# Kernel tuning notes

Measured on AMD Instinct MI355X. Metric: run time of the kernel, lower is better.

## Reference

```python
"""Hybrid streaming encoder trunk, one inference step for two request groups sharing weights.

Layer i (i = 0..DEPTH-1) uses token mixer (i mod 2):
  even layers: forgetting attention (FoX), 12 heads x 64, per-head data-dependent forget gate
  odd layers : stick-breaking attention, 12 heads x 64, strictly causal, no softmax
In every layer a parallel group of 4 cross-attention heads (x 64) reads 256 memory tokens.
One combined input projection per layer yields [q|k|v|(forget logits)|q_mem]; the concatenated
head outputs (768 mixer + 256 memory = 1024) go through one output projection, then a residual add,
then a pre-RMSNorm SwiGLU FFN with residual add. A final RMSNorm ends the trunk.

Inputs:
  x_prompt (BATCH, SEQ, D_MODEL), x_sample (DEC_BATCH, DEC_SEQ, D_MODEL), mem_prompt (BATCH, 256, D_MODEL)
  cache_fox_k / cache_fox_v (N_FOX, DEC_BATCH, PAST_LEN, 12, 64), cache_fox_logf (N_FOX, DEC_BATCH, PAST_LEN, 12)
  cache_sb_k / cache_sb_v (N_SB, DEC_BATCH, PAST_LEN, 12, 64)
  cache_mem_k / cache_mem_v (DEPTH, DEC_BATCH, 256, 4, 64)
  weights: g_mix, w_in_fox, b_f, w_in_sb, g_mem, w_mem_kv, w_out, g_ffn, w_gate_up, w_down, g_final

Returns the tuple:
  y_prompt   (BATCH, SEQ, D_MODEL)
  y_sample   (DEC_BATCH, DEC_SEQ, D_MODEL)
  fox_k_p, fox_v_p (N_FOX, BATCH, SEQ, 12, 64); fox_logf_p (N_FOX, BATCH, SEQ, 12)
  sb_k_p, sb_v_p   (N_SB, BATCH, SEQ, 12, 64)
  mem_k_p, mem_v_p (DEPTH, BATCH, 256, 4, 64)
  fox_k_s, fox_v_s (N_FOX, DEC_BATCH, DEC_SEQ, 12, 64); fox_logf_s (N_FOX, DEC_BATCH, DEC_SEQ, 12)
  sb_k_s, sb_v_s   (N_SB, DEC_BATCH, DEC_SEQ, 12, 64)
"""
import jax, jax.numpy as jnp
from jax import lax

D_MODEL = 1024
BATCH = 8
SEQ = 2048
DEPTH = 4
DEC_BATCH = 8
DEC_SEQ = 64
PAST_LEN = 2048

Q_BLOCK = 128
HEAD_DIM = 64
N_HEADS = (3 * D_MODEL // 4) // HEAD_DIM
MIX_WIDTH = N_HEADS * HEAD_DIM
MEM_WIDTH = D_MODEL // 4
N_MEM_HEADS = MEM_WIDTH // HEAD_DIM
N_MEM = 256
D_FF = -(-8 * D_MODEL // (3 * 256)) * 256
N_FOX = (DEPTH + 1) // 2
N_SB = DEPTH // 2
FOX_IN = 3 * MIX_WIDTH + N_HEADS + MEM_WIDTH
SB_IN = 3 * MIX_WIDTH + MEM_WIDTH
EPS = 1e-6
SCALE = HEAD_DIM ** -0.5


def rmsnorm(x, g):
    xf = x.astype(jnp.float32)
    y = xf * lax.rsqrt(jnp.mean(xf * xf, axis=-1, keepdims=True) + EPS)
    return (y * g.astype(jnp.float32)).astype(x.dtype)


def to_blocks(a):
    b, t = a.shape[:2]
    return jnp.moveaxis(a.reshape((b, t // Q_BLOCK, Q_BLOCK) + a.shape[2:]), 1, 0)


def from_blocks(a):
    a = jnp.moveaxis(a, 0, 1)
    return a.reshape((a.shape[0], a.shape[1] * a.shape[2]) + a.shape[3:])


def fox_block(q, k, v, cq, ck, qpos, kpos):
    s = jnp.einsum('bqhd,bkhd->bhqk', q.astype(jnp.float32), k.astype(jnp.float32)) * SCALE
    s = s + jnp.transpose(cq, (0, 2, 1))[..., :, None] - jnp.transpose(ck, (0, 2, 1))[..., None, :]
    mask = kpos[None, :] <= qpos[:, None]
    p = jax.nn.softmax(jnp.where(mask, s, -jnp.inf), axis=-1)
    return jnp.einsum('bhqk,bkhd->bqhd', p.astype(v.dtype), v)


def sb_block(q, k, v, qpos, kpos):
    z = jnp.einsum('bqhd,bkhd->bhqk', q.astype(jnp.float32), k.astype(jnp.float32)) * SCALE
    mask = kpos[None, :] < qpos[:, None]
    u = jnp.where(mask, jax.nn.log_sigmoid(-z), 0.0)
    rest = lax.cumsum(u, axis=3, reverse=True) - u
    a = jnp.where(mask, jnp.exp(jax.nn.log_sigmoid(z) + rest), 0.0)
    return jnp.einsum('bhqk,bkhd->bqhd', a.astype(v.dtype), v)


def mem_attend(qm, mk, mv):
    s = jnp.einsum('bqhd,bmhd->bhqm', qm.astype(jnp.float32), mk.astype(jnp.float32)) * SCALE
    p = jax.nn.softmax(s, axis=-1)
    return jnp.einsum('bhqm,bmhd->bqhd', p.astype(mv.dtype), mv)


def heads(a, n):
    b, t = a.shape[:2]
    return a.reshape(b, t, n, HEAD_DIM)


def fox_mixer(hn, w_in, b_f, past):
    proj = hn @ w_in
    q, k, v, fg, qm = jnp.split(proj, [MIX_WIDTH, 2 * MIX_WIDTH, 3 * MIX_WIDTH, 3 * MIX_WIDTH + N_HEADS], axis=-1)
    q, k, v = heads(q, N_HEADS), heads(k, N_HEADS), heads(v, N_HEADS)
    logf = jax.nn.log_sigmoid((fg + b_f).astype(jnp.float32))
    t = hn.shape[1]
    if past is None:
        c = jnp.cumsum(logf, axis=1)
        pos = jnp.arange(t)
        def body(a):
            qb, cb, pb = a
            return fox_block(qb, k, v, cb, c, pb, pos)
        o = from_blocks(lax.map(body, (to_blocks(q), to_blocks(c), pos.reshape(-1, Q_BLOCK))))
    else:
        pk, pv, plf = past
        p_len = pk.shape[1]
        k_all = jnp.concatenate([pk.astype(k.dtype), k], axis=1)
        v_all = jnp.concatenate([pv.astype(v.dtype), v], axis=1)
        c_all = jnp.cumsum(jnp.concatenate([plf.astype(jnp.float32), logf], axis=1), axis=1)
        o = fox_block(q, k_all, v_all, c_all[:, p_len:], c_all, p_len + jnp.arange(t), jnp.arange(p_len + t))
    return o, heads(qm, N_MEM_HEADS), (k, v, logf)


def sb_mixer(hn, w_in, past):
    proj = hn @ w_in
    q, k, v, qm = jnp.split(proj, [MIX_WIDTH, 2 * MIX_WIDTH, 3 * MIX_WIDTH], axis=-1)
    q, k, v = heads(q, N_HEADS), heads(k, N_HEADS), heads(v, N_HEADS)
    t = hn.shape[1]
    if past is None:
        pos = jnp.arange(t)
        def body(a):
            qb, pb = a
            return sb_block(qb, k, v, pb, pos)
        o = from_blocks(lax.map(body, (to_blocks(q), pos.reshape(-1, Q_BLOCK))))
    else:
        pk, pv = past
        p_len = pk.shape[1]
        k_all = jnp.concatenate([pk.astype(k.dtype), k], axis=1)
        v_all = jnp.concatenate([pv.astype(v.dtype), v], axis=1)
        o = sb_block(q, k_all, v_all, p_len + jnp.arange(t), jnp.arange(p_len + t))
    return o, heads(qm, N_MEM_HEADS), (k, v)


def finish_layer(x, o_mix, qm, mk, mv, w_out, g_ffn, w_gate_up, w_down):
    b, t = x.shape[:2]
    o_mem = mem_attend(qm, mk, mv)
    o = jnp.concatenate([o_mix.reshape(b, t, MIX_WIDTH), o_mem.reshape(b, t, MEM_WIDTH)], axis=-1)
    x = x + o @ w_out
    gate, up = jnp.split(rmsnorm(x, g_ffn) @ w_gate_up, 2, axis=-1)
    return x + (jax.nn.silu(gate) * up) @ w_down


def setup_inputs(seed: int = 0) -> dict:
    key = jax.random.key(seed)
    ks = jax.random.split(key, 24)
    nrm = lambda k, shape, s=1.0: jax.random.normal(k, shape, jnp.float32) * s
    return {
        "x_prompt": nrm(ks[0], (BATCH, SEQ, D_MODEL)),
        "x_sample": nrm(ks[1], (DEC_BATCH, DEC_SEQ, D_MODEL)),
        "mem_prompt": nrm(ks[2], (BATCH, N_MEM, D_MODEL)),
        "cache_fox_k": nrm(ks[3], (N_FOX, DEC_BATCH, PAST_LEN, N_HEADS, HEAD_DIM)),
        "cache_fox_v": nrm(ks[4], (N_FOX, DEC_BATCH, PAST_LEN, N_HEADS, HEAD_DIM)),
        "cache_fox_logf": jax.nn.log_sigmoid(2.0 + nrm(ks[5], (N_FOX, DEC_BATCH, PAST_LEN, N_HEADS))),
        "cache_sb_k": nrm(ks[6], (N_SB, DEC_BATCH, PAST_LEN, N_HEADS, HEAD_DIM)),
        "cache_sb_v": nrm(ks[7], (N_SB, DEC_BATCH, PAST_LEN, N_HEADS, HEAD_DIM)),
        "cache_mem_k": nrm(ks[8], (DEPTH, DEC_BATCH, N_MEM, N_MEM_HEADS, HEAD_DIM)),
        "cache_mem_v": nrm(ks[9], (DEPTH, DEC_BATCH, N_MEM, N_MEM_HEADS, HEAD_DIM)),
        "g_mix": 1.0 + nrm(ks[10], (DEPTH, D_MODEL), 0.02),
        "w_in_fox": nrm(ks[11], (N_FOX, D_MODEL, FOX_IN), D_MODEL ** -0.5),
        "b_f": 2.0 + nrm(ks[12], (N_FOX, N_HEADS), 0.5),
        "w_in_sb": nrm(ks[13], (N_SB, D_MODEL, SB_IN), D_MODEL ** -0.5),
        "g_mem": 1.0 + nrm(ks[14], (DEPTH, D_MODEL), 0.02),
        "w_mem_kv": nrm(ks[15], (DEPTH, D_MODEL, 2 * MEM_WIDTH), D_MODEL ** -0.5),
        "w_out": nrm(ks[16], (DEPTH, MIX_WIDTH + MEM_WIDTH, D_MODEL), (MIX_WIDTH + MEM_WIDTH) ** -0.5),
        "g_ffn": 1.0 + nrm(ks[17], (DEPTH, D_MODEL), 0.02),
        "w_gate_up": nrm(ks[18], (DEPTH, D_MODEL, 2 * D_FF), D_MODEL ** -0.5),
        "w_down": nrm(ks[19], (DEPTH, D_FF, D_MODEL), D_FF ** -0.5),
        "g_final": 1.0 + nrm(ks[20], (D_MODEL,), 0.02),
    }


def reference(x_prompt, x_sample, mem_prompt, cache_fox_k, cache_fox_v, cache_fox_logf, cache_sb_k, cache_sb_v,
              cache_mem_k, cache_mem_v, g_mix, w_in_fox, b_f, w_in_sb, g_mem, w_mem_kv, w_out, g_ffn,
              w_gate_up, w_down, g_final):
    xp, xs = x_prompt, x_sample
    fk_p, fv_p, fl_p, sk_p, sv_p, mk_p_l, mv_p_l = [], [], [], [], [], [], []
    fk_s, fv_s, fl_s, sk_s, sv_s = [], [], [], [], []
    for i in range(DEPTH):
        j = i // 2
        mkv = rmsnorm(mem_prompt, g_mem[i]) @ w_mem_kv[i]
        mk_p, mv_p = jnp.split(mkv, 2, axis=-1)
        mk_p, mv_p = heads(mk_p, N_MEM_HEADS), heads(mv_p, N_MEM_HEADS)
        mk_p_l.append(mk_p)
        mv_p_l.append(mv_p)
        hp = rmsnorm(xp, g_mix[i])
        hs = rmsnorm(xs, g_mix[i])
        if i % 2 == 0:
            op, qmp, (k, v, lf) = fox_mixer(hp, w_in_fox[j], b_f[j], None)
            os_, qms, (k2, v2, lf2) = fox_mixer(hs, w_in_fox[j], b_f[j],
                                                (cache_fox_k[j], cache_fox_v[j], cache_fox_logf[j]))
            fk_p.append(k); fv_p.append(v); fl_p.append(lf)
            fk_s.append(k2); fv_s.append(v2); fl_s.append(lf2)
        else:
            op, qmp, (k, v) = sb_mixer(hp, w_in_sb[j], None)
            os_, qms, (k2, v2) = sb_mixer(hs, w_in_sb[j], (cache_sb_k[j], cache_sb_v[j]))
            sk_p.append(k); sv_p.append(v)
            sk_s.append(k2); sv_s.append(v2)
        xp = finish_layer(xp, op, qmp, mk_p, mv_p, w_out[i], g_ffn[i], w_gate_up[i], w_down[i])
        xs = finish_layer(xs, os_, qms, cache_mem_k[i].astype(xs.dtype), cache_mem_v[i].astype(xs.dtype),
                          w_out[i], g_ffn[i], w_gate_up[i], w_down[i])
    y_prompt = rmsnorm(xp, g_final)
    y_sample = rmsnorm(xs, g_final)
    return (y_prompt, y_sample,
            jnp.stack(fk_p), jnp.stack(fv_p), jnp.stack(fl_p), jnp.stack(sk_p), jnp.stack(sv_p),
            jnp.stack(mk_p_l), jnp.stack(mv_p_l),
            jnp.stack(fk_s), jnp.stack(fv_s), jnp.stack(fl_s), jnp.stack(sk_s), jnp.stack(sv_s))
```

## Files before the change

kernel.hip:

```cpp
#include <hip/hip_runtime.h>
#include <hip/hip_cooperative_groups.h>
#include <cstdio>
#include <cstdint>
namespace cg = cooperative_groups;

#ifndef ONE_LAUNCH
#define ONE_LAUNCH 1
#endif

#ifndef SP2V
#define SP2V true
#endif
#ifndef DUP
#define DUP 0
#endif
#ifndef NO_PIN
#define NO_PIN 0
#endif
#ifndef NO_ATT
#define NO_ATT 0
#endif
#ifndef NO_POUT
#define NO_POUT 0
#endif
// ... 366 lines not shown
                    *(u32x4*)(xb + off0 + (unsigned)((ai * 128 + m * 16) * DM + bj * 128)) = pack8(v0, v1);
                    ss += ((v0[0] * v0[0] + v0[1] * v0[1]) + (v0[2] * v0[2] + v0[3] * v0[3])) + ((v1[0] * v1[0] + v1[1] * v1[1]) + (v1[2] * v1[2] + v1[3] * v1[3]));
                }
                ss += __shfl_xor(ss, 16); ss += __shfl_xor(ss, 32);
                if (fq == 0) ssq_out[(size_t)row * 16 + u.pn * 4 + wc] = ss;
            }
    }
};

struct EpiGU {
    static constexpr bool PERM = true, AFTER_DRAIN = false;
    unsigned char* ws;
    __device__ __forceinline__ void operator()(const f32x4 (&acc)[2][2][4][2], const pg8::Unit& u, int wr, int wc, int fr_, int fq_) const {
        int fr = fr_, fq = fq_; asm volatile("" : "+v"(fr), "+v"(fq));
        const float* ssq = (const float*)(ws + WS_SSQB); bf16_t* act = (bf16_t*)(ws + WS_ACT);
        float rsv[2][4];
#pragma unroll
        for (int ai = 0; ai < 2; ++ai)
#pragma unroll
            for (int m = 0; m < 4; ++m) rsv[ai][m] = rstd16c(ssq, u.pm * 256 + ai * 128 + wr * 64 + m * 16 + fr, fq);
        asm volatile("" ::: "memory");
#pragma unroll
        for (int ai = 0; ai < 2; ++ai)
#pragma unroll
            for (int m = 0; m < 4; ++m) {
                const int row = u.pm * 256 + ai * 128 + wr * 64 + m * 16 + fr;
                const float rs = rsv[ai][m];
                f32x4 a2[2];
#pragma unroll
                for (int n = 0; n < 2; ++n) {
                    const f32x4 g = acc[ai][0][m][n] * rs, up = acc[ai][1][m][n] * rs;
#pragma unroll
                    for (int j = 0; j < 4; ++j) a2[n][j] = g[j] * __builtin_amdgcn_rcpf(1.f + __expf(-g[j])) * up[j];
                }
                *(u32x4*)(act + (size_t)row * DFF + u.pn * 128 + wc * 32 + fq * 8) = pack8(a2[0], a2[1]);
            }
    }
};

__device__ __forceinline__ float wave_sum(float v) {
#pragma unroll
    for (int o = 1; o < 64; o <<= 1) v += __shfl_xor(v, o);
    return v;
}
__device__ __forceinline__ void tr_item(const float* src, int ldw, const float* g, bf16_t* dst, int ldk, int nvalid, LAS float* scr, int lane) {
    const int nn = lane & 31;
    float tv[32];
#pragma unroll
    for (int i = 0; i < 32; ++i) { const int kk = 2 * i + (lane >> 5); tv[i] = (nn < nvalid) ? src[(size_t)kk * ldw + nn] : 0.f; }
#pragma unroll
    for (int i = 0; i < 32; ++i) { const int kk = 2 * i + (lane >> 5); float v = tv[i]; if (g) v *= g[kk]; scr[kk * 33 + nn] = v; }
    asm volatile("s_waitcnt lgkmcnt(0)" ::: "memory");
    const int c = lane & 7;
#pragma unroll
    for (int j = 0; j < 4; ++j) { const int n = (lane >> 3) + 8 * j; const LAS float* s = scr + (8 * c) * 33 + n;
        u32x4 o; o.x = cvt_pk_bf16(s[0 * 33], s[1 * 33]); o.y = cvt_pk_bf16(s[2 * 33], s[3 * 33]); o.z = cvt_pk_bf16(s[4 * 33], s[5 * 33]); o.w = cvt_pk_bf16(s[6 * 33], s[7 * 33]);
        *(u32x4*)(dst + (size_t)n * ldk + 8 * c) = o; }
    asm volatile("s_waitcnt lgkmcnt(0)" ::: "memory");
}

__device__ __forceinline__ void small_res_gemm(LAS unsigned char* lds, const bf16_t* A, const bf16_t* Bt, int K, bf16_t* xb, float* ssq, int tile) {
    int tid_ = threadIdx.x; asm volatile("" : "+v"(tid_));
    const int tid = tid_, lane = tid & 63, wid = tid >> 6, fr = lane & 15, fq = lane >> 4;
    const int rt = tile >> 3, ct = tile & 7, row0 = rt * 16, colb = ct * 128;
    const int ksl = K >> 3, nsteps = ksl >> 5;
    const bf16_t* ap = A + (size_t)(row0 + fr) * K + wid * ksl + fq * 8; const bf16_t* bp = Bt + (size_t)(colb + fr) * K + wid * ksl + fq * 8;
    f32x4 acc[8];
#pragma unroll
    for (int n = 0; n < 8; ++n) acc[n] = (f32x4){0.f, 0.f, 0.f, 0.f};
    for (int s0 = 0; s0 < nsteps; s0 += 4) {
        bf16x8 a[4], b[4][8];
#pragma unroll
        for (int i = 0; i < 4; ++i) if (s0 + i < nsteps) { a[i] = *(const bf16x8*)(ap + (s0 + i) * 32);
#pragma unroll
            for (int n = 0; n < 8; ++n) b[i][n] = *(const bf16x8*)(bp + (size_t)n * 16 * K + (s0 + i) * 32); }
#pragma unroll
        for (int i = 0; i < 4; ++i) if (s0 + i < nsteps) {
#pragma unroll
            for (int n = 0; n < 8; ++n) acc[n] = __builtin_amdgcn_mfma_f32_16x16x32_bf16(a[i], b[i][n], acc[n], 0, 0, 0); }
    }
    LAS f32x4* part = (LAS f32x4*)lds;
    LAS float* red = (LAS float*)(lds + 65536);
#pragma unroll
    for (int n = 0; n < 8; ++n) part[(wid * 8 + n) * 64 + lane] = acc[n];
    __syncthreads();
    f32x4 tot = part[wid * 64 + lane];
#pragma unroll
    for (int w = 1; w < 8; ++w) tot += part[(w * 8 + wid) * 64 + lane];
    const int col0 = colb + wid * 16;
    float ssp[4];
#pragma unroll
    for (int j = 0; j < 4; ++j) { const size_t o = (size_t)(row0 + fq * 4 + j) * DM + col0 + fr; const float v = __uint_as_float((unsigned)xb[o] << 16) + tot[j]; xb[o] = f2bf(v); ssp[j] = v * v; }
#pragma unroll
    for (int j = 0; j < 4; ++j) { ssp[j] += __shfl_xor(ssp[j], 1); ssp[j] += __shfl_xor(ssp[j], 2); ssp[j] += __shfl_xor(ssp[j], 4); ssp[j] += __shfl_xor(ssp[j], 8); }
    if (fr == 0) {
#pragma unroll
        for (int j = 0; j < 4; ++j) red[wid * 16 + fq * 4 + j] = ssp[j];
    }
    __syncthreads();
    if (tid < 16) { float t = 0.f;
#pragma unroll
        for (int w = 0; w < 8; ++w) t += red[w * 16 + tid];
        ssq[(size_t)(row0 + tid) * 16 + ct] = t;
        if (ct == 0) { *(f32x4*)(ssq + (size_t)(row0 + tid) * 16 + 8) = (f32x4){0.f, 0.f, 0.f, 0.f}; *(f32x4*)(ssq + (size_t)(row0 + tid) * 16 + 12) = (f32x4){0.f, 0.f, 0.f, 0.f}; } }
    __syncthreads();
}

constexpr int KPITCH = 144, VPITCH = 192;
constexpr int A_KS = 0, A_VS = 2 * 64 * KPITCH, A_C2 = A_VS + 2 * 64 * VPITCH, A_SCAN = A_C2 + 2560 * 4, A_UNIT = A_SCAN + 64, A_FLAG = A_UNIT + 64, A_END = A_FLAG + 64;
constexpr float THR_SB = 32.f, THR_FOX = 40.f;
__device__ __forceinline__ int crow(int i, int h) { return (i & 3) + 8 * (i >> 2) + 4 * h; }

__device__ __forceinline__ void fox_cumsum(LAS float* c2, LAS float* scan, const float* A, int split, const float* B, int n) {
    int tid_ = threadIdx.x; asm volatile("" : "+v"(tid_));
    const int tid = tid_, lane = tid & 63, wid = tid >> 6;
    float v[5]; float s = 0.f; const int t0 = tid * 5;
#pragma unroll
    for (int e = 0; e < 5; ++e) { const int t = t0 + e; float x = 0.f; if (t < n) x = (t < split) ? A[(size_t)t * NH] : B[(size_t)(t - split) * NH]; s += x; v[e] = s; }
    float w = s;
#pragma unroll
    for (int off = 1; off < 64; off <<= 1) { const float y = __shfl_up(w, off); if (lane >= off) w += y; }
    if (lane == 63) scan[wid] = w;
    __syncthreads();
    float base = w - s;
    for (int k = 0; k < wid; ++k) base += scan[k];
#pragma unroll
    for (int e = 0; e < 5; ++e) { const int t = t0 + e; if (t < n) c2[t] = (base + v[e]) * LOG2E; }
    __syncthreads();
}

typedef short v4i16_t __attribute__((ext_vector_type(4)));
__device__ __forceinline__ s16x4 vtr(const LAS unsigned char* p) { return __builtin_bit_cast(s16x4, __builtin_amdgcn_ds_read_tr16_b64_v4i16((LAS v4i16_t*)p)); }
template <bool SB>
__device__ __forceinline__ void att_tile(const LAS unsigned char* ks, const LAS unsigned char* vs, int kt, const LAS float* c2, int h, int r, const bf16x8 (&qf)[4], bool needmask, int qpos,
                                         float& mrun, float& lrun, float& Rc, f32x16& o0, f32x16& o1) {
            const int kv0 = 64 * kt;
            f32x16 p0, p1;
            if (!SB && c2) {
#pragma unroll
                for (int g = 0; g < 4; ++g) { const f32x4 ca = *(const LAS f32x4*)(c2 + kv0 + 8 * g + 4 * h), cb = *(const LAS f32x4*)(c2 + kv0 + 32 + 8 * g + 4 * h);
#pragma unroll
                    for (int e = 0; e < 4; ++e) { p0[4 * g + e] = -ca[e]; p1[4 * g + e] = -cb[e]; } }
            } else {
#pragma unroll
                for (int i = 0; i < 16; ++i) { p0[i] = 0.f; p1[i] = 0.f; }
            }
#pragma unroll
            for (int s = 0; s < 4; ++s) {
                const bf16x8 a0 = *(const LAS bf16x8*)(ks + r * KPITCH + 32 * s + 16 * h);
                const bf16x8 a1 = *(const LAS bf16x8*)(ks + (32 + r) * KPITCH + 32 * s + 16 * h);
                p0 = __builtin_amdgcn_mfma_f32_32x32x16_bf16(a0, qf[s], p0, 0, 0, 0);
                p1 = __builtin_amdgcn_mfma_f32_32x32x16_bf16(a1, qf[s], p1, 0, 0, 0);
            }
            const LAS unsigned char* vtb = vs + (4 * h + ((r & 15) >> 2)) * VPITCH + (r >> 4) * 32 + (r & 3) * 8;
            s16x4 vlo0[4], vhi0[4], vlo1[4], vhi1[4];
#pragma unroll
            for (int ps = 0; ps < 4; ++ps) {
                vlo0[ps] = vtr(vtb + (16 * ps) * VPITCH); vhi0[ps] = vtr(vtb + (16 * ps + 8) * VPITCH);
                vlo1[ps] = vtr(vtb + (16 * ps) * VPITCH + 64); vhi1[ps] = vtr(vtb + (16 * ps + 8) * VPITCH + 64);
            }
            __builtin_amdgcn_sched_barrier(0);
            if constexpr (!SB) {
                if (needmask) {
#pragma unroll
                    for (int i = 0; i < 16; ++i) { const int kv = kv0 + crow(i, h); if (kv > qpos) p0[i] = -1e30f; if (kv + 32 > qpos) p1[i] = -1e30f; }
                }
                float tm = fmaxf(p0[0], p1[0]);
#pragma unroll
                for (int i = 1; i < 16; ++i) tm = fmaxf(tm, fmaxf(p0[i], p1[i]));
                tm = fmaxf(tm, __shfl_xor(tm, 32));
                const float mnew = fmaxf(mrun, tm);
                {
                    const float alpha = __builtin_amdgcn_exp2f(mrun - mnew); mrun = mnew; lrun *= alpha;
#pragma unroll
                    for (int i = 0; i < 16; ++i) { o0[i] *= alpha; o1[i] *= alpha; }
                }
                float rsum = 0.f;
#pragma unroll
                for (int i = 0; i < 16; ++i) { p0[i] = __builtin_amdgcn_exp2f(p0[i] - mrun); p1[i] = __builtin_amdgcn_exp2f(p1[i] - mrun); rsum += p0[i] + p1[i]; }
                lrun += rsum;
            } else {
                f32x16 B0, B1;
#pragma unroll
                for (int i = 0; i < 16; ++i) {
                    const float e0 = __builtin_amdgcn_exp2f(fminf(p0[i], 80.f)), e1 = __builtin_amdgcn_exp2f(fminf(p1[i], 80.f));
                    float m0 = __builtin_amdgcn_rcpf(1.f + e0), m1 = __builtin_amdgcn_rcpf(1.f + e1);
                    float b0 = e0 * m0, b1 = e1 * m1;
                    if (needmask) { const int kv = kv0 + crow(i, h); if (kv >= qpos) { m0 = 1.f; b0 = 0.f; } if (kv + 32 >= qpos) { m1 = 1.f; b1 = 0.f; } }
                    p0[i] = m0; p1[i] = m1; B0[i] = b0; B1[i] = b1;
                }
                float T[8], To[8];
#pragma unroll
                for (int g = 0; g < 4; ++g) { T[g] = (p0[4 * g] * p0[4 * g + 1]) * (p0[4 * g + 2] * p0[4 * g + 3]); T[4 + g] = (p1[4 * g] * p1[4 * g + 1]) * (p1[4 * g + 2] * p1[4 * g + 3]); }
#pragma unroll
                for (int k = 0; k < 8; ++k) To[k] = __shfl_xor(T[k], 32);
                float rc = Rc;
#pragma unroll
                for (int k = 7; k >= 0; --k) {
                    const float w3 = rc * (h == 0 ? To[k] : 1.f);
                    const int g = k & 3;
                    if (k >= 4) { const float w2 = w3 * p1[4 * g + 3], w1 = w2 * p1[4 * g + 2], w0 = w1 * p1[4 * g + 1];
                        p1[4 * g + 3] = B1[4 * g + 3] * w3; p1[4 * g + 2] = B1[4 * g + 2] * w2; p1[4 * g + 1] = B1[4 * g + 1] * w1; p1[4 * g] = B1[4 * g] * w0; }
                    else { const float w2 = w3 * p0[4 * g + 3], w1 = w2 * p0[4 * g + 2], w0 = w1 * p0[4 * g + 1];
                        p0[4 * g + 3] = B0[4 * g + 3] * w3; p0[4 * g + 2] = B0[4 * g + 2] * w2; p0[4 * g + 1] = B0[4 * g + 1] * w1; p0[4 * g] = B0[4 * g] * w0; }
                    rc *= T[k] * To[k];
                }
                Rc = rc;
            }
            bf16x8 pf[4];
            { u32x4 w;
              w.x = cvt_pk_bf16(p0[0], p0[1]); w.y = cvt_pk_bf16(p0[2], p0[3]); w.z = cvt_pk_bf16(p0[4], p0[5]); w.w = cvt_pk_bf16(p0[6], p0[7]); pf[0] = __builtin_bit_cast(bf16x8, w);
              w.x = cvt_pk_bf16(p0[8], p0[9]); w.y = cvt_pk_bf16(p0[10], p0[11]); w.z = cvt_pk_bf16(p0[12], p0[13]); w.w = cvt_pk_bf16(p0[14], p0[15]); pf[1] = __builtin_bit_cast(bf16x8, w);
              w.x = cvt_pk_bf16(p1[0], p1[1]); w.y = cvt_pk_bf16(p1[2], p1[3]); w.z = cvt_pk_bf16(p1[4], p1[5]); w.w = cvt_pk_bf16(p1[6], p1[7]); pf[2] = __builtin_bit_cast(bf16x8, w);
              w.x = cvt_pk_bf16(p1[8], p1[9]); w.y = cvt_pk_bf16(p1[10], p1[11]); w.z = cvt_pk_bf16(p1[12], p1[13]); w.w = cvt_pk_bf16(p1[14], p1[15]); pf[3] = __builtin_bit_cast(bf16x8, w); }
#pragma unroll
            for (int ps = 0; ps < 4; ++ps) {
                const s16x4 lo0 = vlo0[ps], hi0 = vhi0[ps], lo1 = vlo1[ps], hi1 = vhi1[ps];
                const bf16x8 va0 = (bf16x8){lo0[0], lo0[1], lo0[2], lo0[3], hi0[0], hi0[1], hi0[2], hi0[3]};
                const bf16x8 va1 = (bf16x8){lo1[0], lo1[1], lo1[2], lo1[3], hi1[0], hi1[1], hi1[2], hi1[3]};
                o0 = __builtin_amdgcn_mfma_f32_32x32x16_bf16(va0, pf[ps], o0, 0, 0, 0);
                o1 = __builtin_amdgcn_mfma_f32_32x32x16_bf16(va1, pf[ps], o1, 0, 0, 0);
            }
}

template <bool SB, bool F32>
__device__ __forceinline__ void attn_unit(LAS unsigned char* lds, const bf16_t* Q, int nq, int qpos0, const void* K1, const void* V1, int ld1,
                                          const float* K2, const float* V2, int ksplit, int ntile, bool causal, const LAS float* c2, bf16_t* O, float kmax,
                                          const float* csA = nullptr, int cs_split = 0, const float* csB = nullptr, int cs_n = 0) {
    int tid_ = threadIdx.x; asm volatile("" : "+v"(tid_));
    const int tid = tid_, lane = tid & 63, wid = __builtin_amdgcn_readfirstlane(tid >> 6), r = lane & 31, h = lane >> 5;
    const bool active = (wid * 32 < nq);
    bf16x8 qf[4];
#pragma unroll
    for (int s = 0; s < 4; ++s) qf[s] = active ? *(const bf16x8*)(Q + (size_t)(wid * 32 + r) * HD + 16 * s + 8 * h) : (bf16x8){0, 0, 0, 0, 0, 0, 0, 0};
    const int qmin = qpos0 + wid * 32, qmax = qmin + 31, qpos = qmin + r;
    const bool prune = SB || (kmax > 0.f);
    float qn = 0.f;
    if (!SB && prune) {
#pragma unroll
        for (int s_ = 0; s_ < 4; ++s_)
#pragma unroll
            for (int e = 0; e < 8; ++e) { const float f = __uint_as_float(((unsigned)(unsigned short)qf[s_][e]) << 16); qn += f * f; }
        qn += __shfl_xor(qn, 32); qn = sqrtf(qn) * kmax;
    }
    volatile LAS int* flags = (volatile LAS int*)(lds + A_FLAG);
    f32x16 o0, o1;
#pragma unroll
    for (int i = 0; i < 16; ++i) { o0[i] = 0.f; o1[i] = 0.f; }
    float mrun = -1e30f, lrun = 0.f, Rc = 1.f;
    u32x4 krA, vrA, krB, vrB; f32x4 kfA[2], vfA[2], kfB[2], vfB[2];
    const int srow = tid >> 3, sch = tid & 7;
#define ATT_LOAD(kt, X) do { if constexpr (F32) { _Pragma("unroll") for (int i_ = 0; i_ < 2; ++i_) { const int idx_ = tid + 512 * i_, row_ = idx_ >> 4, c4_ = idx_ & 15, key_ = (kt) * 64 + row_; \
            const float* kp_ = key_ < ksplit ? (const float*)K1 + (size_t)key_ * ld1 : K2 + (size_t)(key_ - ksplit) * ld1; \
            const float* vp_ = key_ < ksplit ? (const float*)V1 + (size_t)key_ * ld1 : V2 + (size_t)(key_ - ksplit) * ld1; \
            kf##X[i_] = *(const f32x4*)(kp_ + c4_ * 4); vf##X[i_] = *(const f32x4*)(vp_ + c4_ * 4); } } \
        else { kr##X = *(const u32x4*)((const bf16_t*)K1 + ((size_t)(kt) * 64 + srow) * HD + sch * 8); vr##X = *(const u32x4*)((const bf16_t*)V1 + ((size_t)(kt) * 64 + srow) * HD + sch * 8); } } while (0)
#define ATT_STORE(buf, X) do { LAS unsigned char* ks_ = lds + A_KS + (buf) * 64 * KPITCH; LAS unsigned char* vs_ = lds + A_VS + (buf) * 64 * VPITCH; \
        if constexpr (F32) { _Pragma("unroll") for (int i_ = 0; i_ < 2; ++i_) { const int idx_ = tid + 512 * i_, row_ = idx_ >> 4, c4_ = idx_ & 15; \
            *(LAS u32x2*)(ks_ + row_ * KPITCH + c4_ * 8) = pack4(kf##X[i_]); *(LAS u32x2*)(vs_ + row_ * VPITCH + c4_ * 8) = pack4(vf##X[i_]); } } \
        else { *(LAS u32x4*)(ks_ + srow * KPITCH + sch * 16) = kr##X; *(LAS u32x4*)(vs_ + srow * VPITCH + sch * 16) = vr##X; } } while (0)
#define ATT_STEP(IT, LD, ST) { const int it_ = (IT), kt = ntile - 1 - it_, buf = it_ & 1; \
        if (prune && it_ > 0) { volatile LAS int* fl = flags + ((it_ - 1) & 1) * 8; const int all_ = fl[0] & fl[1] & fl[2] & fl[3] & fl[4] & fl[5] & fl[6] & fl[7]; if (all_) break; } \
        if (it_ + 2 < ntile) ATT_LOAD(kt - 2, LD); \
        if (active && !(causal && 64 * kt > qmax)) \
            att_tile<SB>(lds + A_KS + buf * 64 * KPITCH, lds + A_VS + buf * 64 * VPITCH, kt, c2, h, r, qf, causal && (64 * kt + 63 >= qmin), qpos, mrun, lrun, Rc, o0, o1); \
        if (prune && kt > 0) { \
            bool done = true; \
            if (active) { \
                if constexpr (SB) done = __all(Rc < 2.3283064e-10f);   \
                else { const int kn = 64 * kt - 1; done = (kn < qmin) && __all(qn - c2[kn] < mrun - THR_FOX); } \
            } \
            if (lane == 0) flags[(it_ & 1) * 8 + wid] = done ? 1 : 0; \
        } \
        if (it_ + 1 < ntile) ATT_STORE(buf ^ 1, ST); \
        __syncthreads(); }
    ATT_LOAD(ntile - 1, A);
    if (csA) fox_cumsum((LAS float*)c2, (LAS float*)(lds + A_SCAN), csA, cs_split, csB, cs_n);
    ATT_STORE(0, A);
    if (ntile > 1) ATT_LOAD(ntile - 2, A);
    __syncthreads();
    for (int it = 0; it < ntile; it += 2) {
        ATT_STEP(it, B, A)
        if (it + 1 >= ntile) break;
        ATT_STEP(it + 1, A, B)
    }
#undef ATT_STEP
#undef ATT_LOAD
#undef ATT_STORE
    if (active) {
        float inv = 1.f;
        if constexpr (!SB) { const float lt = lrun + __shfl_xor(lrun, 32); inv = 1.f / lt; }
        bf16_t* orow = O + (size_t)(wid * 32 + r) * DM;
#pragma unroll
        for (int g = 0; g < 4; ++g) {
            f32x4 a = (f32x4){o0[4 * g], o0[4 * g + 1], o0[4 * g + 2], o0[4 * g + 3]} * inv, b = (f32x4){o1[4 * g], o1[4 * g + 1], o1[4 * g + 2], o1[4 * g + 3]} * inv;
            *(u32x2*)(orow + 8 * g + 4 * h) = pack4(a); *(u32x2*)(orow + 32 + 8 * g + 4 * h) = pack4(b);
        }
    }
}

#define XB_TMO      128
#define XB_XCNT(j)  (256  + 64 * (j))
#define XB_XSUB(j)  (1280 + 64 * (j))
#define XB_XGEN(j)  (2304 + 64 * (j))
#define XB_TOP      3328
#define XB_TOPGEN   3392
#define XCD_BAR_WORDS 3456
#define XB_SPIN_CAP (1u << 18)
__device__ __forceinline__ unsigned xb_ld(unsigned* p)              { return __hip_atomic_load(p, __ATOMIC_RELAXED, __HIP_MEMORY_SCOPE_AGENT); }
__device__ __forceinline__ unsigned xb_add(unsigned* p, unsigned v) { return __hip_atomic_fetch_add(p, v, __ATOMIC_RELAXED, __HIP_MEMORY_SCOPE_AGENT); }
__device__ __forceinline__ unsigned xb_xcc_id() { return (unsigned)__builtin_amdgcn_s_getreg((3 << 11) | 20) & 0xFu; }
#define XB_SPIN(cond, bar) do { unsigned _sp = 0; while (cond) { __builtin_amdgcn_s_sleep(1); \
    if ((++_sp & 255u) == 0u) { if (xb_ld(&(bar)[XB_TMO])) break; if (_sp > XB_SPIN_CAP) { atomicAdd(&(bar)[XB_TMO], 1u); break; } } } } while (0)
struct XcdBarrier { unsigned* bar; unsigned x; volatile LAS unsigned* st; };
__device__ __forceinline__ XcdBarrier xcd_barrier_post(unsigned* bar, volatile LAS unsigned* st) {
    XcdBarrier b; b.bar = bar; b.x = xb_xcc_id(); b.st = st;
    if (threadIdx.x == 0) (void)xb_add(&bar[XB_XCNT(b.x)], 1u);
    return b;
}
__device__ __forceinline__ void xcd_barrier_complete(unsigned* bar, unsigned x, unsigned& nloc, unsigned& nx) {
    const unsigned G = gridDim.x * gridDim.y * gridDim.z;
    unsigned sum, cnt, mine, sp = 0u;
    for (;;) {
        sum = 0u; cnt = 0u; mine = 0u;
#pragma unroll
        for (unsigned j = 0; j < 16; ++j) { const unsigned c = xb_ld(&bar[XB_XCNT(j)]); sum += c; cnt += (c > 0u) ? 1u : 0u; mine = (j == x) ? c : mine; }
        if (sum == G) break;
        __builtin_amdgcn_s_sleep(1);
        if ((++sp & 255u) == 0u) { if (xb_ld(&bar[XB_TMO])) break; if (sp > XB_SPIN_CAP) { atomicAdd(&bar[XB_TMO], 1u); break; } }
    }
    nloc = mine > 0u ? mine : 1u; nx = cnt > 0u ? cnt : 1u;
}
__device__ __forceinline__ void xcd_barrier(const XcdBarrier& b) {
    asm volatile("s_waitcnt vmcnt(0)" ::: "memory");
    __syncthreads();
    if (threadIdx.x == 0) {
        unsigned* bar = b.bar;
        __builtin_amdgcn_s_waitcnt(0);
        unsigned nloc = b.st[0], nx = b.st[1];
        if (nloc == 0u) { xcd_barrier_complete(bar, b.x, nloc, nx); b.st[0] = nloc; b.st[1] = nx; }
        const unsigned old = xb_add(&bar[XB_XSUB(b.x)], 1u);
        const unsigned gen = old / nloc;
        if (old + 1u == (gen + 1u) * nloc) {
            __builtin_amdgcn_fence(__ATOMIC_RELEASE, "agent");
            asm volatile("s_waitcnt vmcnt(0)" ::: "memory");
            const unsigned og = xb_add(&bar[XB_TOP], 1u);
            const unsigned tg = og / nx;
            if (og + 1u == (tg + 1u) * nx) xb_add(&bar[XB_TOPGEN], 1u);
            else XB_SPIN(xb_ld(&bar[XB_TOPGEN]) == tg, bar);
            __builtin_amdgcn_fence(__ATOMIC_ACQUIRE, "agent");
            xb_add(&bar[XB_XGEN(b.x)], 1u);
            asm volatile("s_waitcnt vmcnt(0)" ::: "memory");
        } else {
            XB_SPIN(xb_ld(&bar[XB_XGEN(b.x)]) == gen, bar);
            __builtin_amdgcn_fence(__ATOMIC_ACQUIRE, "agent");
            asm volatile("s_waitcnt vmcnt(0)" ::: "memory");
        }
    }
    __syncthreads();
}

struct Params { const float* in[21]; float* out; unsigned char* ws; int ph_lo, ph_hi; };
constexpr int LDS_BYTES = pg8::STAGE_BYTES + 4096;
constexpr int N_PHASES = 22;

__global__ void __launch_bounds__(512, 2) mega(Params p) {
    extern __shared__ __attribute__((aligned(16))) unsigned char lds_raw[];
    LAS unsigned char* lds = (LAS unsigned char*)lds_raw;
    const int tid = threadIdx.x, lane = tid & 63, wave = __builtin_amdgcn_readfirstlane(tid >> 6);
    const int G = gridDim.x, bid = blockIdx.x;
    const int lo = p.ph_lo, hi = p.ph_hi;
#define IN(k) (lo <= (k) && (k) < hi)
    volatile LAS unsigned* MISC = (volatile LAS unsigned*)(lds + pg8::STAGE_BYTES);
    if (tid < 2) MISC[tid] = 0u;
    __syncthreads();
    XcdBarrier xbar; xbar.bar = (unsigned*)(p.ws + WS_BAR); xbar.x = 0; xbar.st = MISC;
    if (ONE_LAUNCH) xbar = xcd_barrier_post((unsigned*)(p.ws + WS_BAR), MISC);
#define SEAM(k) do { if (IN(k) && IN((k) + 1)) { xcd_barrier(xbar); if (DUP & 64) { xcd_barrier(xbar); xcd_barrier(xbar); } } } while (0)
    if (lo < 0) cg::this_grid().sync();
#define WSP(T, off) ((T*)(p.ws + (off)))

    if (IN(0) && !NO_P0) for (int rep0 = 0; rep0 < ((DUP & 1) ? 2 : 1); ++rep0) {
        if (bid == 0 && tid < 16) WSP(unsigned, WS_CTR)[tid] = 0u;
        if (rep0 == 0) {
            const int gw_ = bid * 8 + wave; const float* ck = p.in[3];
            for (int ch = gw_; ch < 2 * NB * PAST / 16; ch += G * 8) {
                const float* rp = ck + (size_t)ch * 16 * MIXW; float mx[3] = {0.f, 0.f, 0.f};
#pragma unroll 4
                for (int rr = 0; rr < 16; ++rr) {
#pragma unroll
                    for (int i = 0; i < 3; ++i) { const f32x4 v = *(const f32x4*)(rp + (size_t)rr * MIXW + i * 256 + lane * 4); float q2 = (v[0] * v[0] + v[1] * v[1]) + (v[2] * v[2] + v[3] * v[3]);
                        q2 += __shfl_xor(q2, 1); q2 += __shfl_xor(q2, 2); q2 += __shfl_xor(q2, 4); q2 += __shfl_xor(q2, 8); mx[i] = fmaxf(mx[i], q2); }
                }
                const int jb = ch / (PAST / 16);
                if ((lane & 15) == 0) {
#pragma unroll
                    for (int i = 0; i < 3; ++i) atomicMax(WSP(unsigned, WS_KNMAX) + 384 + jb * NH + i * 4 + (lane >> 4), __float_as_uint(mx[i]));
                }
            }
        }
        LAS float* scr = (LAS float*)(lds + wave * 16384);
        const int gw = bid * 8 + wave, NGW = G * 8;
        constexpr int I_IN = 4 * 16 * 88, I_OUT = 4 * 16 * 32, I_GU = 4 * 16 * 176, I_DN = 4 * 44 * 32, I_MKV = 4 * 16 * 16;
        constexpr int NITEMS = I_IN + I_OUT + I_GU + I_DN + I_MKV;
        for (int it = gw; it < NITEMS; it += NGW) {
            int r = it;
            if (r < I_IN) {
                const int L = r / 1408; r %= 1408; const int kb = r / 88, nb = r % 88; const bool fox = !(L & 1); const int j = L >> 1;
                const float* W = fox ? p.in[11] + (size_t)j * DM * 2572 : p.in[13] + (size_t)j * DM * 2560; const int ldw = fox ? 2572 : 2560;
                const int n0 = nb * 32; int srccol, nvalid = 32;
                if (n0 < 2304) srccol = n0;
                else if (n0 < 2560) srccol = (fox ? 2316 : 2304) + (n0 - 2304);
                else { if (!fox) continue; if (nb == 80) { srccol = 2304; nvalid = 12; } else { srccol = 0; nvalid = 0; } }
                tr_item(W + (size_t)kb * 64 * ldw + srccol, ldw, p.in[10] + L * DM + kb * 64, WSP(bf16_t, WS_WIN) + (size_t)L * NIN_PAD * DM + (size_t)n0 * DM + kb * 64, DM, nvalid, scr, lane);
                continue;
            }
            r -= I_IN;
            if (r < I_OUT) {
                const int L = r / 512; r %= 512; const int kb = r / 32, nb = r % 32;
                tr_item(p.in[16] + (size_t)L * DM * DM + (size_t)kb * 64 * DM + nb * 32, DM, nullptr, WSP(bf16_t, WS_WOUT) + (size_t)L * DM * DM + (size_t)nb * 32 * DM + kb * 64, DM, 32, scr, lane);
                continue;
            }
            r -= I_OUT;
            if (r < I_GU) {
                const int L = r / 2816; r %= 2816; const int kb = r / 176, nb = r % 176; const int pn = nb >> 3, bj = (nb & 7) >> 2, cb = nb & 3;
                const int srccol = bj * DFF + pn * 128 + cb * 32;
                tr_item(p.in[18] + (size_t)L * DM * 2 * DFF + (size_t)kb * 64 * 2 * DFF + srccol, 2 * DFF, p.in[17] + L * DM + kb * 64, WSP(bf16_t, WS_WGU) + (size_t)L * 2 * DFF * DM + (size_t)nb * 32 * DM + kb * 64, DM, 32, scr, lane);
                continue;
            }
            r -= I_GU;
            if (r < I_DN) {
                const int L = r / 1408; r %= 1408; const int kb = r / 32, nb = r % 32;
                tr_item(p.in[19] + (size_t)L * DFF * DM + (size_t)kb * 64 * DM + nb * 32, DM, nullptr, WSP(bf16_t, WS_WDN) + (size_t)L * DM * DFF + (size_t)nb * 32 * DFF + kb * 64, DFF, 32, scr, lane);
                continue;
            }
            r -= I_DN;
            {
                const int L = r / 256; r %= 256; const int kb = r / 16, nb = r % 16;
                tr_item(p.in[15] + (size_t)L * DM * 512 + (size_t)kb * 64 * 512 + nb * 32, 512, p.in[14] + L * DM + kb * 64, WSP(bf16_t, WS_WMKV) + (size_t)L * 512 * DM + (size_t)nb * 32 * DM + kb * 64, DM, 32, scr, lane);
            }
        }
        for (int rowa = gw; rowa < MTOT + NB * NMEM; rowa += 2 * NGW) {
            f32x4 v[2][4]; const float* src[2]; bf16_t* dst[2]; bool ok[2], ismem[2]; int rw[2];
#pragma unroll
            for (int q = 0; q < 2; ++q) { const int row = rowa + q * NGW; rw[q] = row; ok[q] = row < MTOT + NB * NMEM; ismem[q] = row >= MTOT;
                src[q] = ismem[q] ? p.in[2] + (size_t)(row - MTOT) * DM : (row < MP ? p.in[0] + (size_t)row * DM : p.in[1] + (size_t)(row - MP) * DM);
                dst[q] = ismem[q] ? WSP(bf16_t, WS_MPB) + (size_t)(row - MTOT) * DM : WSP(bf16_t, WS_XB) + (size_t)row * DM;
#pragma unroll
                for (int j = 0; j < 4; ++j) v[q][j] = ok[q] ? *(const f32x4*)(src[q] + j * 256 + lane * 4) : (f32x4){0.f, 0.f, 0.f, 0.f}; }
#pragma unroll
            for (int q = 0; q < 2; ++q) if (ok[q]) {
                float ss = 0.f;
#pragma unroll
                for (int j = 0; j < 4; ++j) { const f32x4 w = v[q][j]; ss += (w[0] * w[0] + w[1] * w[1]) + (w[2] * w[2] + w[3] * w[3]); *(u32x2*)(dst[q] + j * 256 + lane * 4) = pack4(w); }
                ss = wave_sum(ss);
                if (ismem[q]) { if (lane == 0) WSP(float, WS_RSTDM)[rw[q] - MTOT] = rsqrtf(ss * (1.0f / DM) + EPS); }
                else if (lane < 16) WSP(float, WS_SSQA)[(size_t)rw[q] * 16 + lane] = (lane == 0) ? ss : 0.f;
            }
        }
        __syncthreads();
    }
    SEAM(0);

#pragma unroll 1
    for (int L = 0; L < 4; ++L) {
        const bool fox = !(L & 1); const int j = L >> 1; const int P0 = 1 + 5 * L;
        if (IN(P0) && !NO_PIN) {
            const int N = fox ? NIN_PAD : 2560;
            { pg8::Gemm g{WSP(bf16_t, WS_XB), WSP(bf16_t, WS_WIN) + (size_t)L * NIN_PAD * DM, MTOT, N, DM}; pg8::StaticOrder S; S.init(MTOT, N, G, bid);
              EpiIn E{p.ws, p.out, p.in[12] + j * NH, fox ? 1 : 0, j};
              if (DUP & 2) pg8::gemm_phase<EpiIn, pg8::StaticOrder, true, SP2V>(lds, g, S, E);
              pg8::gemm_phase<EpiIn, pg8::StaticOrder, true, SP2V>(lds, g, S, E); }
            if (L < 2) {
                const int nl = (L == 0) ? 1 : 3, l0 = (L == 0) ? 0 : 1; const int rot = ((MTOT / 256) * (N / 256)) % G;
                pg8::Gemm g{WSP(bf16_t, WS_MPB), WSP(bf16_t, WS_WMKV) + (size_t)l0 * 512 * DM, NB * NMEM, nl * 512, DM}; pg8::StaticOrder S; S.init(NB * NMEM, nl * 512, G, (bid + G - rot) % G);
                EpiMKV E{p.ws, p.out, l0};
                pg8::gemm_phase<EpiMKV, pg8::StaticOrder, true, SP2V>(lds, g, S, E);
            }
        }
        SEAM(P0);
        if (IN(P0 + 1) && !NO_ATT) {
            LAS float* c2 = (LAS float*)(lds + A_C2); LAS float* scan = (LAS float*)(lds + A_SCAN); volatile LAS int* su = (volatile LAS int*)(lds + A_UNIT);
            constexpr int U_S = NB * NH, U_P = NB * NH * 8, U_MP = NB * NMH * 8, U_MS = NB * NMH, U_TOT = U_S + U_P + U_MP + U_MS;
            float* out = p.out;
            float* ok_s = out + (fox ? O_FKS : O_SKS) + (size_t)j * KVS_L; float* ov_s = out + (fox ? O_FVS : O_SVS) + (size_t)j * KVS_L;
            float* olf_p = out + O_FLP + (size_t)j * MP * NH; float* olf_s = out + O_FLS + (size_t)j * MS * NH;
            bf16_t* OB = WSP(bf16_t, WS_OB);
            for (int rep = 0; rep < ((DUP & 4) ? 2 : 1); ++rep) {
            for (;;) {
                if (tid == 0) su[0] = (int)atomicAdd(WSP(unsigned, WS_CTR) + L + 4 * rep, 1u);
                __syncthreads();
                const int un = su[0];
                __syncthreads();
                if (un >= U_TOT) break;
                if (un < U_S) {
                    const int bh = un, b = bh / NH, h = bh % NH;
                    const float* K1 = (fox ? p.in[3] : p.in[6]) + (size_t)j * NB * PAST * MIXW + (size_t)b * PAST * MIXW + h * HD;
                    const float* V1 = (fox ? p.in[4] : p.in[7]) + (size_t)j * NB * PAST * MIXW + (size_t)b * PAST * MIXW + h * HD;
                    const float* K2 = ok_s + (size_t)b * DSEQ * MIXW + h * HD; const float* V2 = ov_s + (size_t)b * DSEQ * MIXW + h * HD;
                    bf16_t* O = OB + (size_t)(MP + b * DSEQ) * DM + h * HD;
                    const bf16_t* Q = WSP(bf16_t, WS_QHS) + (size_t)bh * DSEQ * HD;
                    if (fox) {
                        float n2 = 0.f;
                        { const float* kr = K2 + (size_t)(tid & 63) * MIXW;
#pragma unroll
                          for (int i = 0; i < 16; ++i) { const f32x4 v = *(const f32x4*)(kr + i * 4); n2 += (v[0] * v[0] + v[1] * v[1]) + (v[2] * v[2] + v[3] * v[3]); }
#pragma unroll
                          for (int o_ = 1; o_ < 64; o_ <<= 1) n2 = fmaxf(n2, __shfl_xor(n2, o_)); }
                        const float kmax = sqrtf(fmaxf(n2, __uint_as_float(WSP(unsigned, WS_KNMAX)[384 + (j * NB + b) * NH + h]))) * 1.01f;
                        attn_unit<false, true>(lds, Q, DSEQ, PAST, K1, V1, MIXW, K2, V2, PAST, (PAST + DSEQ) / 64, true, c2, O, kmax,
                                               p.in[5] + (size_t)j * NB * PAST * NH + (size_t)b * PAST * NH + h, PAST, olf_s + (size_t)b * DSEQ * NH + h, PAST + DSEQ); }
                    else attn_unit<true, true>(lds, Q, DSEQ, PAST, K1, V1, MIXW, K2, V2, PAST, (PAST + DSEQ) / 64, true, nullptr, O, -1.f);
                } else if (un < U_S + U_P) {
                    const int k = un - U_S, qt = 7 - k / (NB * NH), bh = k % (NB * NH), b = bh / NH, h = bh % NH;
                    const bf16_t* Q = WSP(bf16_t, WS_QHP) + ((size_t)bh * SEQ + qt * 256) * HD; const bf16_t* K1 = WSP(bf16_t, WS_KH) + (size_t)bh * SEQ * HD; const bf16_t* V1 = WSP(bf16_t, WS_VT) + (size_t)bh * SEQ * HD;
                    bf16_t* O = OB + (size_t)(b * SEQ + qt * 256) * DM + h * HD;
                    if (fox) {
                        const unsigned* kq = WSP(unsigned, WS_KNMAX) + ((size_t)j * NB * NH + bh) * 2;
                        const float kmax = sqrtf(__uint_as_float(kq[0]) + __uint_as_float(kq[1])) * 1.01f;
                        attn_unit<false, false>(lds, Q, 256, qt * 256, K1, V1, SEQ, nullptr, nullptr, 1 << 30, 4 * (qt + 1), true, c2, O, kmax, olf_p + (size_t)b * SEQ * NH + h, 1 << 30, nullptr, 256 * (qt + 1)); }
                    else attn_unit<true, false>(lds, Q, 256, qt * 256, K1, V1, SEQ, nullptr, nullptr, 1 << 30, 4 * (qt + 1), true, nullptr, O, -1.f);
                } else if (un < U_S + U_P + U_MP) {
                    const int k = un - U_S - U_P, bm = k >> 3, qt = k & 7, b = bm >> 2, mh = bm & 3;
                    attn_unit<false, false>(lds, WSP(bf16_t, WS_QMP) + ((size_t)bm * SEQ + qt * 256) * HD, 256, 0, WSP(bf16_t, WS_MKB) + (size_t)(L * NB * NMH + bm) * NMEM * HD, WSP(bf16_t, WS_MVT) + (size_t)(L * NB * NMH + bm) * NMEM * HD, NMEM,
                                            nullptr, nullptr, 1 << 30, NMEM / 64, false, nullptr, OB + (size_t)(b * SEQ + qt * 256) * DM + MIXW + mh * HD, -1.f);
                } else {
                    const int bm = un - U_S - U_P - U_MP, b = bm >> 2, mh = bm & 3;
                    attn_unit<false, true>(lds, WSP(bf16_t, WS_QMS) + (size_t)bm * DSEQ * HD, DSEQ, 0, p.in[8] + ((size_t)(L * NB + b) * NMEM * NMH + mh) * HD, p.in[9] + ((size_t)(L * NB + b) * NMEM * NMH + mh) * HD, NMH * HD,
                                           nullptr, nullptr, 1 << 30, NMEM / 64, false, nullptr, OB + (size_t)(MP + b * DSEQ) * DM + MIXW + mh * HD, -1.f);
                }
            }
            }
        }
        SEAM(P0 + 1);
        if (IN(P0 + 2) && !NO_POUT) {
            pg8::Gemm g{WSP(bf16_t, WS_OB), WSP(bf16_t, WS_WOUT) + (size_t)L * DM * DM, MP, DM, DM}; pg8::StaticOrder S; S.init(MP, DM, G, bid);
            if (DUP & 8) { EpiRes E2{p.ws, WS_DSSQ, WS_DXB}; pg8::gemm_phase<EpiRes, pg8::StaticOrder, true, SP2V>(lds, g, S, E2); }
            EpiRes E{p.ws, WS_SSQB, WS_XB};
            pg8::gemm_phase<EpiRes, pg8::StaticOrder, true, SP2V>(lds, g, S, E);
            for (int tile = bid; tile < 256; tile += G)
                small_res_gemm(lds, WSP(bf16_t, WS_OB) + (size_t)MP * DM, WSP(bf16_t, WS_WOUT) + (size_t)L * DM * DM, DM, WSP(bf16_t, WS_XB) + (size_t)MP * DM, WSP(float, WS_SSQB) + (size_t)MP * 16, tile);
        }
        SEAM(P0 + 2);
        if (IN(P0 + 3) && !NO_PGU) {
            pg8::Gemm g{WSP(bf16_t, WS_XB), WSP(bf16_t, WS_WGU) + (size_t)L * 2 * DFF * DM, MTOT, 2 * DFF, DM}; pg8::StaticOrder S; S.init(MTOT, 2 * DFF, G, bid);
            EpiGU E{p.ws};
            if (DUP & 16) pg8::gemm_phase<EpiGU, pg8::StaticOrder, true, SP2V>(lds, g, S, E);
            pg8::gemm_phase<EpiGU, pg8::StaticOrder, true, SP2V>(lds, g, S, E);
        }
        SEAM(P0 + 3);
        if (IN(P0 + 4) && !NO_PDN) {
            pg8::Gemm g{WSP(bf16_t, WS_ACT), WSP(bf16_t, WS_WDN) + (size_t)L * DM * DFF, MP, DM, DFF}; pg8::StaticOrder S; S.init(MP, DM, G, bid);
            if (DUP & 32) { EpiRes E2{p.ws, WS_DSSQ, WS_DXB}; pg8::gemm_phase<EpiRes, pg8::StaticOrder, true, SP2V>(lds, g, S, E2); }
            EpiRes E{p.ws, WS_SSQA, WS_XB};
            pg8::gemm_phase<EpiRes, pg8::StaticOrder, true, SP2V>(lds, g, S, E);
            for (int tile = bid; tile < 256; tile += G)
                small_res_gemm(lds, WSP(bf16_t, WS_ACT) + (size_t)MP * DFF, WSP(bf16_t, WS_WDN) + (size_t)L * DM * DFF, DFF, WSP(bf16_t, WS_XB) + (size_t)MP * DM, WSP(float, WS_SSQA) + (size_t)MP * 16, tile);
        }
        SEAM(P0 + 4);
    }
    if (IN(21)) {
        const int gw = bid * 8 + wave, NGW = G * 8;
        const bf16_t* XB = WSP(bf16_t, WS_XB); const float* g_final = p.in[20]; float* out = p.out;
        for (int row0 = gw; row0 < MTOT; row0 += 2 * NGW) {
            const int row1 = row0 + NGW; const bool has1 = row1 < MTOT;
            const float rs0 = rstd16(WSP(float, WS_SSQA), row0), rs1 = has1 ? rstd16(WSP(float, WS_SSQA), row1) : 0.f;
            u32x2 x0[4], x1[4];
#pragma unroll
            for (int j = 0; j < 4; ++j) { x0[j] = *(const u32x2*)(XB + (size_t)row0 * DM + j * 256 + lane * 4); x1[j] = has1 ? *(const u32x2*)(XB + (size_t)row1 * DM + j * 256 + lane * 4) : (u32x2){0u, 0u}; }
#pragma unroll
            for (int j = 0; j < 4; ++j) { const int c = j * 256 + lane * 4; const f32x4 gv = *(const f32x4*)(g_final + c);
                *(f32x4*)(out + (size_t)row0 * DM + c) = unpack4(x0[j]) * rs0 * gv;
                if (has1) *(f32x4*)(out + (size_t)row1 * DM + c) = unpack4(x1[j]) * rs1 * gv; }
        }
    }
#undef IN
#undef SEAM
#undef WSP
}

extern "C" void kernel_launch(void* const* d_in, const int* in_sizes, int n_in, void* d_out, int out_size, void* d_ws, size_t ws_size, hipStream_t stream) {
    static int grid = 0;
    if (grid == 0) {
        if (n_in != 21 || (size_t)out_size != O_END || ws_size < (DUP ? WS_DEND : WS_END)) { fprintf(stderr, "kernel_launch: unexpected sizes n_in %d out %d ws %zu (need %zu)\n", n_in, out_size, ws_size, (size_t)WS_END); grid = -1; return; }
        int dev = 0, cus = 0, per_cu = 0;
        hipGetDevice(&dev); hipDeviceGetAttribute(&cus, hipDeviceAttributeMultiprocessorCount, dev);
        if (hipFuncSetAttribute((const void*)mega, hipFuncAttributeMaxDynamicSharedMemorySize, LDS_BYTES) != hipSuccess) { fprintf(stderr, "kernel_launch: hipFuncSetAttribute failed\n"); grid = -1; return; }
        if (hipOccupancyMaxActiveBlocksPerMultiprocessor(&per_cu, (const void*)mega, 512, LDS_BYTES) != hipSuccess || per_cu < 1) { fprintf(stderr, "kernel_launch: occupancy query says %d\n", per_cu); per_cu = 1; }
        (void)hipGetLastError();
        grid = cus * 1;
    }
    if (grid < 0) return;
    Params p{};
    for (int i = 0; i < 21; ++i) p.in[i] = (const float*)d_in[i];
    p.out = (float*)d_out; p.ws = (unsigned char*)d_ws;
#if ONE_LAUNCH
    if (hipMemsetAsync((char*)d_ws + WS_KNMAX, 0, (WS_BAR - WS_KNMAX) + 16384, stream) != hipSuccess) { fprintf(stderr, "kernel_launch: memset failed\n"); return; }
    p.ph_lo = 0; p.ph_hi = N_PHASES;
    void* args[] = {&p};
    hipError_t e = hipLaunchCooperativeKernel((void*)mega, dim3(grid), dim3(512), args, LDS_BYTES, stream);
    if (e != hipSuccess) fprintf(stderr, "cooperative launch failed: %s (grid %d)\n", hipGetErrorString(e), grid);
#else
    for (int ph = 0; ph < N_PHASES; ++ph) {
        p.ph_lo = ph; p.ph_hi = ph + 1;
        hipLaunchKernelGGL(mega, dim3(grid), dim3(512), LDS_BYTES, stream, p);
    }
#endif
}
```

Baseline: 2.575 ms.

## Compute FoX cache key-norm max inside each decode unit and defer V transposed loads

Drops the phase-0 grid-wide pass that reduced past-cache key norms into a workspace array with atomics. Each decode FoX attention unit now scans its own head's 2048 cached keys with a block-wide reduction right before the attention. This removes a separate global pass and its atomics from phase 0, but adds extra reads and two syncthreads to each decode unit. It also moves the LDS transposed V loads from before the softmax to just before the PV MFMAs, which lowers register pressure at the cost of less latency hiding.

```diff
diff --git a/kernel.hip b/kernel.hip
--- a/kernel.hip
+++ b/kernel.hip
@@ -542,14 +542,6 @@
                 p0 = __builtin_amdgcn_mfma_f32_32x32x16_bf16(a0, qf[s], p0, 0, 0, 0);
                 p1 = __builtin_amdgcn_mfma_f32_32x32x16_bf16(a1, qf[s], p1, 0, 0, 0);
             }
-            const LAS unsigned char* vtb = vs + (4 * h + ((r & 15) >> 2)) * VPITCH + (r >> 4) * 32 + (r & 3) * 8;
-            s16x4 vlo0[4], vhi0[4], vlo1[4], vhi1[4];
-#pragma unroll
-            for (int ps = 0; ps < 4; ++ps) {
-                vlo0[ps] = vtr(vtb + (16 * ps) * VPITCH); vhi0[ps] = vtr(vtb + (16 * ps + 8) * VPITCH);
-                vlo1[ps] = vtr(vtb + (16 * ps) * VPITCH + 64); vhi1[ps] = vtr(vtb + (16 * ps + 8) * VPITCH + 64);
-            }
-            __builtin_amdgcn_sched_barrier(0);
             if constexpr (!SB) {
                 if (needmask) {
 #pragma unroll
@@ -603,9 +595,11 @@
               w.x = cvt_pk_bf16(p0[8], p0[9]); w.y = cvt_pk_bf16(p0[10], p0[11]); w.z = cvt_pk_bf16(p0[12], p0[13]); w.w = cvt_pk_bf16(p0[14], p0[15]); pf[1] = __builtin_bit_cast(bf16x8, w);
               w.x = cvt_pk_bf16(p1[0], p1[1]); w.y = cvt_pk_bf16(p1[2], p1[3]); w.z = cvt_pk_bf16(p1[4], p1[5]); w.w = cvt_pk_bf16(p1[6], p1[7]); pf[2] = __builtin_bit_cast(bf16x8, w);
               w.x = cvt_pk_bf16(p1[8], p1[9]); w.y = cvt_pk_bf16(p1[10], p1[11]); w.z = cvt_pk_bf16(p1[12], p1[13]); w.w = cvt_pk_bf16(p1[14], p1[15]); pf[3] = __builtin_bit_cast(bf16x8, w); }
+            const LAS unsigned char* vtb = vs + (4 * h + ((r & 15) >> 2)) * VPITCH + (r >> 4) * 32 + (r & 3) * 8;
 #pragma unroll
             for (int ps = 0; ps < 4; ++ps) {
-                const s16x4 lo0 = vlo0[ps], hi0 = vhi0[ps], lo1 = vlo1[ps], hi1 = vhi1[ps];
+                const s16x4 lo0 = vtr(vtb + (16 * ps) * VPITCH), hi0 = vtr(vtb + (16 * ps + 8) * VPITCH);
+                const s16x4 lo1 = vtr(vtb + (16 * ps) * VPITCH + 64), hi1 = vtr(vtb + (16 * ps + 8) * VPITCH + 64);
                 const bf16x8 va0 = (bf16x8){lo0[0], lo0[1], lo0[2], lo0[3], hi0[0], hi0[1], hi0[2], hi0[3]};
                 const bf16x8 va1 = (bf16x8){lo1[0], lo1[1], lo1[2], lo1[3], hi1[0], hi1[1], hi1[2], hi1[3]};
                 o0 = __builtin_amdgcn_mfma_f32_32x32x16_bf16(va0, pf[ps], o0, 0, 0, 0);
@@ -772,23 +766,6 @@
 
     if (IN(0) && !NO_P0) for (int rep0 = 0; rep0 < ((DUP & 1) ? 2 : 1); ++rep0) {
         if (bid == 0 && tid < 16) WSP(unsigned, WS_CTR)[tid] = 0u;
-        if (rep0 == 0) {
-            const int gw_ = bid * 8 + wave; const float* ck = p.in[3];
-            for (int ch = gw_; ch < 2 * NB * PAST / 16; ch += G * 8) {
-                const float* rp = ck + (size_t)ch * 16 * MIXW; float mx[3] = {0.f, 0.f, 0.f};
-#pragma unroll 4
-                for (int rr = 0; rr < 16; ++rr) {
-#pragma unroll
-                    for (int i = 0; i < 3; ++i) { const f32x4 v = *(const f32x4*)(rp + (size_t)rr * MIXW + i * 256 + lane * 4); float q2 = (v[0] * v[0] + v[1] * v[1]) + (v[2] * v[2] + v[3] * v[3]);
-                        q2 += __shfl_xor(q2, 1); q2 += __shfl_xor(q2, 2); q2 += __shfl_xor(q2, 4); q2 += __shfl_xor(q2, 8); mx[i] = fmaxf(mx[i], q2); }
-                }
-                const int jb = ch / (PAST / 16);
-                if ((lane & 15) == 0) {
-#pragma unroll
-                    for (int i = 0; i < 3; ++i) atomicMax(WSP(unsigned, WS_KNMAX) + 384 + jb * NH + i * 4 + (lane >> 4), __float_as_uint(mx[i]));
-                }
-            }
-        }
         LAS float* scr = (LAS float*)(lds + wave * 16384);
         const int gw = bid * 8 + wave, NGW = G * 8;
         constexpr int I_IN = 4 * 16 * 88, I_OUT = 4 * 16 * 32, I_GU = 4 * 16 * 176, I_DN = 4 * 44 * 32, I_MKV = 4 * 16 * 16;
@@ -897,7 +874,26 @@
                           for (int i = 0; i < 16; ++i) { const f32x4 v = *(const f32x4*)(kr + i * 4); n2 += (v[0] * v[0] + v[1] * v[1]) + (v[2] * v[2] + v[3] * v[3]); }
 #pragma unroll
                           for (int o_ = 1; o_ < 64; o_ <<= 1) n2 = fmaxf(n2, __shfl_xor(n2, o_)); }
-                        const float kmax = sqrtf(fmaxf(n2, __uint_as_float(WSP(unsigned, WS_KNMAX)[384 + (j * NB + b) * NH + h]))) * 1.01f;
+                        { float mx = 0.f;
+#pragma unroll 1
+                          for (int r0 = 0; r0 < PAST; r0 += 32 * 16) {
+                              f32x4 kv[16];
+#pragma unroll
+                              for (int i = 0; i < 16; ++i) kv[i] = *(const f32x4*)(K1 + (size_t)(r0 + i * 32 + (tid >> 4)) * MIXW + (tid & 15) * 4);
+#pragma unroll
+                              for (int i = 0; i < 16; ++i) { float q2 = (kv[i][0] * kv[i][0] + kv[i][1] * kv[i][1]) + (kv[i][2] * kv[i][2] + kv[i][3] * kv[i][3]);
+                                  q2 += __shfl_xor(q2, 1); q2 += __shfl_xor(q2, 2); q2 += __shfl_xor(q2, 4); q2 += __shfl_xor(q2, 8); mx = fmaxf(mx, q2); }
+                          }
+#pragma unroll
+                          for (int o_ = 16; o_ < 64; o_ <<= 1) mx = fmaxf(mx, __shfl_xor(mx, o_));
+                          if ((tid & 63) == 0) scan[tid >> 6] = mx;
+                          __syncthreads();
+                          float m8 = scan[0];
+#pragma unroll
+                          for (int w = 1; w < 8; ++w) m8 = fmaxf(m8, scan[w]);
+                          __syncthreads();
+                          n2 = fmaxf(n2, m8); }
+                        const float kmax = sqrtf(n2) * 1.01f;
                         attn_unit<false, true>(lds, Q, DSEQ, PAST, K1, V1, MIXW, K2, V2, PAST, (PAST + DSEQ) / 64, true, c2, O, kmax,
                                                p.in[5] + (size_t)j * NB * PAST * NH + (size_t)b * PAST * NH + h, PAST, olf_s + (size_t)b * DSEQ * NH + h, PAST + DSEQ); }
                     else attn_unit<true, true>(lds, Q, DSEQ, PAST, K1, V1, MIXW, K2, V2, PAST, (PAST + DSEQ) / 64, true, nullptr, O, -1.f);
```

New measurement: 2.545 ms. No clear change (-1.2%).
